# Performance work log

Hardware: AMD Instinct MI355X
Metric: run time of the kernel (lower is better)

The kernel has to match this reference:

```python
import jax, jax.numpy as jnp
from jax import lax

D_MODEL = 2048
BATCH = 4
SEQ = 2048
DEPTH = 4

GRID_W = 64
CTX_LEN = 256
N_MIXERS = 3
EPS = 1e-6
NEG_INF = -1e30

D_FF = ((8 * D_MODEL // 3 + 255) // 256) * 256

GLA_HEADS = 4
GLA_DK = D_MODEL // 2
GLA_DV = D_MODEL
GLA_DK_HEAD = GLA_DK // GLA_HEADS
GLA_DV_HEAD = GLA_DV // GLA_HEADS
GLA_RANK = 16
GLA_TAU = 16.0
GLA_CHUNK = 64
GLA_IN = 2 * GLA_DK + 2 * GLA_DV + 2 * GLA_RANK

SWA_HEAD_DIM = 64
SWA_HEADS = D_MODEL // SWA_HEAD_DIM
SWA_KV_HEADS = 4
SWA_GROUP = SWA_HEADS // SWA_KV_HEADS
SWA_WINDOW = 128
SWA_BLOCK = 128
SWA_IN = (SWA_HEADS + 2 * SWA_KV_HEADS) * SWA_HEAD_DIM
ROPE_BASE = 10000.0

GMLP_WIDTH = D_MODEL
GMLP_CHUNK = 128
GMLP_GROUPS = 16
GMLP_GROUP_DIM = GMLP_WIDTH // GMLP_GROUPS

N_A = (DEPTH + 2) // 3
N_B = (DEPTH + 1) // 3
N_C = DEPTH // 3


F32 = jnp.float32


def rmsnorm(x, g):
    xf = x.astype(F32)
    y = xf * lax.rsqrt(jnp.mean(xf * xf, axis=-1, keepdims=True) + EPS)
    return (y * g.astype(F32)).astype(x.dtype)


def layernorm(x, g, b):
    xf = x.astype(F32)
    mu = jnp.mean(xf, axis=-1, keepdims=True)
    var = jnp.mean(jnp.square(xf - mu), axis=-1, keepdims=True)
    return ((xf - mu) * lax.rsqrt(var + EPS) * g.astype(F32) + b.astype(F32)).astype(x.dtype)


def swiglu(h, w1, w3, w2):
    return (jax.nn.silu(h @ w1) * (h @ w3)) @ w2


def axial_rope_tables(n_tokens):
    rows = n_tokens // GRID_W
    quarter = SWA_HEAD_DIM // 4
    inv_freq = ROPE_BASE ** (-jnp.arange(quarter, dtype=F32) / quarter)
    row = jnp.repeat(jnp.arange(rows), GRID_W).astype(F32)
    col = jnp.tile(jnp.arange(GRID_W), rows).astype(F32)
    ang_r = row[:, None] * inv_freq
    ang_c = col[:, None] * inv_freq
    ang = jnp.concatenate([ang_r, ang_r, ang_c, ang_c], axis=-1)
    return jnp.cos(ang), jnp.sin(ang)


def apply_axial_rope(x, cos, sin):
    half, quarter = SWA_HEAD_DIM // 2, SWA_HEAD_DIM // 4

    def rot_half(a):
        return jnp.concatenate([-a[..., quarter:], a[..., :quarter]], axis=-1)

    rot = jnp.concatenate([rot_half(x[..., :half]), rot_half(x[..., half:])], axis=-1)
    return (x * cos + rot * sin).astype(x.dtype)


def gla_chunk_scan(q, k, v, g, s0):
    B, H, T, DK = q.shape
    n = T // GLA_CHUNK

    def split(a):
        return a.reshape(B, H, n, GLA_CHUNK, a.shape[-1]).transpose(2, 0, 1, 3, 4)

    mask = jnp.tril(jnp.ones((GLA_CHUNK, GLA_CHUNK), bool))[:, :, None]

    def step(s, inp):
        qc, kc, vc, gc = inp
        b = jnp.cumsum(gc.astype(F32), axis=2)
        o_inter = jnp.einsum('bhik,bhkv->bhiv', qc * jnp.exp(b), s)
        diff = b[:, :, :, None, :] - b[:, :, None, :, :]
        decay = jnp.where(mask, jnp.exp(jnp.where(mask, diff, 0.0)), 0.0)
        att = jnp.einsum('bhik,bhjk,bhijk->bhij', qc, kc, decay)
        o_intra = jnp.einsum('bhij,bhjv->bhiv', att, vc)
        b_last = b[:, :, -1:, :]
        s_new = (jnp.exp(b_last[:, :, 0, :])[..., None] * s
                 + jnp.einsum('bhjk,bhjv->bhkv', kc * jnp.exp(b_last - b), vc))
        return s_new, o_inter + o_intra

    s_fin, o = lax.scan(step, s0, (split(q), split(k), split(v), split(g)))
    return o.transpose(1, 2, 0, 3, 4).reshape(B, H, T, v.shape[-1]), s_fin


def gla_mixer(hx, hc, w_in, wa2, ba, onorm_g, wo, need_ctx):
    B, L, _ = hx.shape
    Lc = hc.shape[1]
    h = jnp.concatenate([hc, hx], axis=1)
    T = Lc + L
    p = h @ w_in
    q, k, v, og, a_f, a_b = jnp.split(
        p, [GLA_DK, 2 * GLA_DK, 2 * GLA_DK + GLA_DV, 2 * GLA_DK + 2 * GLA_DV,
            2 * GLA_DK + 2 * GLA_DV + GLA_RANK], axis=-1)

    def heads(a):
        return a.reshape(B, T, GLA_HEADS, -1).transpose(0, 2, 1, 3)

    q = heads(q) * (GLA_DK_HEAD ** -0.5)
    k, v = heads(k), heads(v)

    def log_decay(a, d):
        return heads(jax.nn.log_sigmoid((a @ wa2[d] + ba[d]).astype(F32)) / GLA_TAU)

    g_f, g_b = log_decay(a_f, 0), log_decay(a_b, 1)
    s0 = jnp.zeros((B, GLA_HEADS, GLA_DK_HEAD, GLA_DV_HEAD), F32)
    o_f, _ = gla_chunk_scan(q, k, v, g_f, s0)

    def rev(a):
        return jnp.concatenate([jnp.flip(a[:, :, :Lc], 2), jnp.flip(a[:, :, Lc:], 2)], axis=2)

    o_b, _ = gla_chunk_scan(rev(q), rev(k), rev(v), rev(g_b), s0)
    o = o_f + rev(o_b)
    o = rmsnorm(o, onorm_g.reshape(GLA_HEADS, 1, GLA_DV_HEAD))
    o = o.transpose(0, 2, 1, 3).reshape(B, T, GLA_DV).astype(hx.dtype) * jax.nn.silu(og)
    yx = o[:, Lc:] @ wo
    yc = (o[:, :Lc] @ wo) if need_ctx else None
    return yx, yc


def sink_softmax(logits, sink):
    s = jnp.broadcast_to(sink.astype(F32).reshape(SWA_KV_HEADS, SWA_GROUP, 1, 1),
                         logits.shape[:-1] + (1,))
    return jax.nn.softmax(jnp.concatenate([s, logits], axis=-1), axis=-1)[..., 1:]


def swa_mixer(hx, hc, w_in, sink, wo, cos, sin, need_ctx):
    B, L, _ = hx.shape
    Lc = hc.shape[1]
    scale = SWA_HEAD_DIM ** -0.5
    nq, nk = SWA_HEADS * SWA_HEAD_DIM, SWA_KV_HEADS * SWA_HEAD_DIM

    def proj(h):
        p = h @ w_in
        n = h.shape[1]
        q = p[..., :nq].reshape(B, n, SWA_KV_HEADS, SWA_GROUP, SWA_HEAD_DIM)
        k = p[..., nq:nq + nk].reshape(B, n, SWA_KV_HEADS, SWA_HEAD_DIM)
        v = p[..., nq + nk:].reshape(B, n, SWA_KV_HEADS, SWA_HEAD_DIM)
        return q, k, v

    qc, kc, vc = proj(hc)
    qx, kx, vx = proj(hx)
    qx = apply_axial_rope(qx, cos[:, None, None, :], sin[:, None, None, :]) * scale
    kx = apply_axial_rope(kx, cos[:, None, :], sin[:, None, :])
    qc = qc * scale

    pad = ((0, 0), (SWA_WINDOW, SWA_WINDOW), (0, 0), (0, 0))
    kx_p, vx_p = jnp.pad(kx, pad), jnp.pad(vx, pad)
    span = SWA_BLOCK + 2 * SWA_WINDOW

    def block(j):
        start = j * SWA_BLOCK
        qb = lax.dynamic_slice_in_dim(qx, start, SWA_BLOCK, axis=1)
        kb = lax.dynamic_slice_in_dim(kx_p, start, span, axis=1)
        vb = lax.dynamic_slice_in_dim(vx_p, start, span, axis=1)
        qpos = start + jnp.arange(SWA_BLOCK)
        kpos = start - SWA_WINDOW + jnp.arange(span)
        valid = ((jnp.abs(qpos[:, None] - kpos[None, :]) <= SWA_WINDOW)
                 & (kpos[None, :] >= 0) & (kpos[None, :] < L))
        lw = jnp.where(valid, jnp.einsum('bqkgd,bskd->bkgqs', qb, kb).astype(F32), NEG_INF)
        lc = jnp.einsum('bqkgd,bskd->bkgqs', qb, kc).astype(F32)
        p = sink_softmax(jnp.concatenate([lc, lw], axis=-1), sink).astype(vb.dtype)
        return (jnp.einsum('bkgqs,bskd->bqkgd', p[..., :Lc], vc)
                + jnp.einsum('bkgqs,bskd->bqkgd', p[..., Lc:], vb))

    o = lax.map(block, jnp.arange(L // SWA_BLOCK))
    o = jnp.moveaxis(o, 0, 1).reshape(B, L, nq)
    yx = o @ wo
    yc = None
    if need_ctx:
        pc = sink_softmax(jnp.einsum('bqkgd,bskd->bkgqs', qc, kc).astype(F32), sink).astype(vc.dtype)
        oc = jnp.einsum('bkgqs,bskd->bqkgd', pc, vc).reshape(B, Lc, nq)
        yc = oc @ wo
    return yx, yc


def gmlp_mixer(h, w_in, ln_g, ln_b, ws, bs, wo):
    B, T, _ = h.shape
    p = jax.nn.gelu(h @ w_in)
    u, v = p[..., :GMLP_WIDTH], p[..., GMLP_WIDTH:]
    v = layernorm(v, ln_g, ln_b)
    vg = v.reshape(B, T // GMLP_CHUNK, GMLP_CHUNK, GMLP_GROUPS, GMLP_GROUP_DIM)
    mixed = jnp.einsum('gij,bnjgc->bnigc', ws, vg) + bs.T[None, None, :, :, None]
    return (u * mixed.reshape(B, T, GMLP_WIDTH)) @ wo


def setup_inputs(seed: int = 0) -> dict:
    key = jax.random.key(seed)
    ks = jax.random.split(key, 26)
    D, F = D_MODEL, D_FF
    nrm = jax.random.normal
    return {
        "x": nrm(ks[0], (BATCH, SEQ, D), F32),
        "c": nrm(ks[1], (BATCH, D), F32),
        "ctx": nrm(ks[2], (BATCH, CTX_LEN, D), F32),
        "c_ctx": nrm(ks[3], (D,), F32),
        "ada_w": nrm(ks[4], (DEPTH, D, 6 * D), F32) * (0.5 * D ** -0.5),
        "ada_b": nrm(ks[5], (DEPTH, 6 * D), F32) * 0.02,
        "norm_g": 1.0 + 0.05 * nrm(ks[6], (DEPTH, 4, D), F32),
        "ffn_w1": nrm(ks[7], (DEPTH, D, F), F32) * D ** -0.5,
        "ffn_w3": nrm(ks[8], (DEPTH, D, F), F32) * D ** -0.5,
        "ffn_w2": nrm(ks[9], (DEPTH, F, D), F32) * F ** -0.5,
        "gla_w_in": nrm(ks[10], (N_A, D, GLA_IN), F32) * D ** -0.5,
        "gla_wa2": nrm(ks[11], (N_A, 2, GLA_RANK, GLA_DK), F32) * GLA_RANK ** -0.5,
        "gla_ba": nrm(ks[12], (N_A, 2, GLA_DK), F32) * 0.1,
        "gla_onorm_g": 1.0 + 0.05 * nrm(ks[13], (N_A, GLA_DV), F32),
        "gla_wo": nrm(ks[14], (N_A, GLA_DV, D), F32) * GLA_DV ** -0.5,
        "attn_w_in": nrm(ks[15], (N_B, D, SWA_IN), F32) * D ** -0.5,
        "attn_sink": nrm(ks[16], (N_B, SWA_HEADS), F32) * 0.5,
        "attn_wo": nrm(ks[17], (N_B, SWA_HEADS * SWA_HEAD_DIM, D), F32) * (SWA_HEADS * SWA_HEAD_DIM) ** -0.5,
        "gmlp_w_in": nrm(ks[18], (N_C, D, 2 * GMLP_WIDTH), F32) * D ** -0.5,
        "gmlp_ln_g": 1.0 + 0.05 * nrm(ks[19], (N_C, GMLP_WIDTH), F32),
        "gmlp_ln_b": 0.02 * nrm(ks[20], (N_C, GMLP_WIDTH), F32),
        "gmlp_ws": nrm(ks[21], (N_C, GMLP_GROUPS, GMLP_CHUNK, GMLP_CHUNK), F32) * GMLP_CHUNK ** -0.5,
        "gmlp_bs": 1.0 + 0.1 * nrm(ks[22], (N_C, GMLP_GROUPS, GMLP_CHUNK), F32),
        "gmlp_wo": nrm(ks[23], (N_C, GMLP_WIDTH, D), F32) * GMLP_WIDTH ** -0.5,
    }


def reference(x, c, ctx, c_ctx, ada_w, ada_b, norm_g, ffn_w1, ffn_w3, ffn_w2,
              gla_w_in, gla_wa2, gla_ba, gla_onorm_g, gla_wo,
              attn_w_in, attn_sink, attn_wo,
              gmlp_w_in, gmlp_ln_g, gmlp_ln_b, gmlp_ws, gmlp_bs, gmlp_wo):
    L = x.shape[1]
    cos, sin = axial_rope_tables(L)
    cx = ctx
    for i in range(DEPTH):
        last = i == DEPTH - 1
        kind, slot = i % N_MIXERS, i // N_MIXERS
        mod_x = (jax.nn.silu(c) @ ada_w[i] + ada_b[i])[:, None, :]
        mod_c = (jax.nn.silu(c_ctx) @ ada_w[i] + ada_b[i])[None, None, :]
        shm, scm, gm, shf, scf, gf = jnp.split(mod_x, 6, axis=-1)
        shm_c, scm_c, gm_c, shf_c, scf_c, gf_c = jnp.split(mod_c, 6, axis=-1)

        hx = rmsnorm(x, norm_g[i, 0]) * (1.0 + scm) + shm
        hc = rmsnorm(cx, norm_g[i, 0]) * (1.0 + scm_c) + shm_c
        if kind == 0:
            yx, yc = gla_mixer(hx, hc, gla_w_in[slot], gla_wa2[slot], gla_ba[slot],
                               gla_onorm_g[slot], gla_wo[slot], not last)
        elif kind == 1:
            yx, yc = swa_mixer(hx, hc, attn_w_in[slot], attn_sink[slot], attn_wo[slot],
                               cos, sin, not last)
# ... rest of the reference not shown
```

## Files before the change

kernel.hip:

```cpp
#define MK_ONE_LAUNCH 1
#include <hip/hip_runtime.h>
#include <cstdio>
#include <cstdint>

#define LAS __attribute__((address_space(3)))
#define GAS __attribute__((address_space(1)))

namespace pg8 {
#define PG8_LAS __attribute__((address_space(3)))
typedef unsigned short bf16_t;
typedef short bf16x8 __attribute__((ext_vector_type(8)));
typedef float f32x4 __attribute__((ext_vector_type(4)));
typedef float f32x2 __attribute__((ext_vector_type(2)));
typedef unsigned u32x4 __attribute__((ext_vector_type(4)));
typedef unsigned u32x2 __attribute__((ext_vector_type(2)));
constexpr int BM = 256, BK = 64, HALF = 128, HTB = HALF * BK * 2  , STAGE_BYTES = 8 * HTB, NXCD = 8, WGM = 4;

__host__ __device__ __forceinline__ int lds_byte(int r, int c) { const int st = (r >> 4) * 2 + (c >> 5), rr = r & 15, cc = c & 31, ob = rr * 64 + cc * 2; return st * 1024 + (ob ^ (((ob >> 9) & 1) << 5)); }
__host__ __device__ __forceinline__ void stage_rc(int b, int& R, int& C) { const int st = b / 1024, sb = b % 1024, swz = sb ^ (((sb >> 9) & 1) << 5); R = (st >> 1) * 16 + swz / 64; C = (st & 1) * 32 + (swz % 64) / 2; }
__host__ __device__ __forceinline__ int perm32(int rho) { const int n = rho >> 4, i = rho & 15; return 8 * (i >> 2) + 4 * n + (i & 3); }

struct Unit { int pm, pn, k0, nt, part; };
struct Gemm { const bf16_t* A; const bf16_t* Bt; int M, N, K, ldk; };

struct Sched {
    int nM, nN, nwg, G, c, skip;
    __device__ __forceinline__ void init(int nM_, int nN_, int G_, int c_, int skip_) { nM = nM_; nN = nN_; nwg = nM * nN; G = G_; c = c_; skip = skip_; one = 0; opm = 0; opn = 0; dual = 0; se = 0; so = 0; }
    int one, opm, opn;
    int dual, se, so;
    __device__ __forceinline__ void init_one(bool valid, int pm_, int pn_) { nM = nN = nwg = G = c = skip = 0; dual = 0; se = 0; so = 0; one = valid ? 1 : -1; opm = pm_; opn = pn_; }
    __device__ __forceinline__ bool next(int i, Unit& u) const {
        u.k0 = 0; u.nt = 0; u.part = -1;
        if (one) { if (one < 0 || i > 0) return false; u.pm = opm; u.pn = opn; return true; }
        if (dual && i >= 1) { if (i > 1) return false; const int sl = c & 7; u.pm = 9 * (c >> 6); u.pn = (c >> 3) & 7; u.part = sl; u.nt = (sl & 1) ? so : se; u.k0 = 64 * ((sl >> 1) * (se + so) + (sl & 1) * se); return true; }
        const long L = (long)i * G + c; if (L >= nwg) return false;
        int wgid = (int)L; { const int q = nwg / NXCD, r = nwg % NXCD, xcd = wgid % NXCD, off = wgid / NXCD; wgid = (xcd < r ? xcd * (q + 1) : r * (q + 1) + (xcd - r) * q) + off; }
        const int nig = WGM * nN, gid = wgid / nig, fm = gid * WGM, gsz = (nM - fm) < WGM ? (nM - fm) : WGM;
        int pm = fm + ((wgid % nig) % gsz); u.pn = (wgid % nig) / gsz;
        if (skip) pm = pm + (pm >> 3) + 1;
        u.pm = pm; return true;
    }
    __device__ __forceinline__ void a_ready(const Unit&) const {}
    __device__ __forceinline__ void done(const Unit&) const {}
};

typedef __bf16 bf16x2_t __attribute__((ext_vector_type(2)));
__device__ __forceinline__ unsigned cvt_pk_bf16(float lo, float hi) { const f32x2 v = {lo, hi}; const bf16x2_t b = __builtin_convertvector(v, bf16x2_t); return __builtin_bit_cast(unsigned, b); }
__device__ __forceinline__ float silu_f(float x) { return x * __builtin_amdgcn_rcpf(1.0f + __builtin_amdgcn_exp2f(-1.44269504f * x)); }
__device__ __forceinline__ float gelu_tanh_f(float x) { const float z = 0.7978845608f * (x + 0.044715f * x * x * x); return x * __builtin_amdgcn_rcpf(1.0f + __builtin_amdgcn_exp2f(-2.88539008f * z)); }
__device__ __forceinline__ u32x4 pack8(const f32x4& a, const f32x4& b) { u32x4 w; w.x = cvt_pk_bf16(a[0], a[1]); w.y = cvt_pk_bf16(a[2], a[3]); w.z = cvt_pk_bf16(b[0], b[1]); w.w = cvt_pk_bf16(b[2], b[3]); return w; }
__device__ __forceinline__ u32x2 pack4(const f32x4& a) { u32x2 w; w.x = cvt_pk_bf16(a[0], a[1]); w.y = cvt_pk_bf16(a[2], a[3]); return w; }

struct EpiF32 {
    static constexpr bool PERM = false, AFTER_DRAIN = false;
    float* C; int ldc;
    __device__ __forceinline__ void operator()(const f32x4 (&acc)[2][2][4][2], const Unit& u, int wr, int wc, int fr, int fq) const {
        const int row0 = u.pm * BM + wr * 64 + fr, col0 = u.pn * BM + wc * 32 + 4 * fq;
#pragma unroll
        for (int ai = 0; ai < 2; ++ai)
#pragma unroll
            for (int m = 0; m < 4; ++m) { float* rowp = C + (size_t)(row0 + ai * HALF + m * 16) * ldc + col0;
#pragma unroll
                for (int bj = 0; bj < 2; ++bj)
#pragma unroll
                    for (int n = 0; n < 2; ++n) *(f32x4*)(rowp + bj * HALF + n * 16) = acc[ai][bj][m][n]; }
    }
};
struct EpiY {
    static constexpr bool PERM = true, AFTER_DRAIN = false;
    bf16_t* Y; bf16_t* P; int ldc;
    __device__ __forceinline__ void operator()(const f32x4 (&acc)[2][2][4][2], const Unit& u, int wr, int wc, int fr, int fq) const {
        const int col0 = u.pn * BM + wc * 32 + 8 * fq;
        bf16_t* base; int row0;
        if (u.part >= 0) { base = P + (size_t)u.part * 1024 * ldc; row0 = (u.pm / 9) * BM + wr * 64 + fr; } else { base = Y; row0 = u.pm * BM + wr * 64 + fr; }
#pragma unroll
        for (int ai = 0; ai < 2; ++ai)
#pragma unroll
            for (int m = 0; m < 4; ++m) { bf16_t* rowp = base + (size_t)(row0 + ai * HALF + m * 16) * ldc + col0;
#pragma unroll
                for (int bj = 0; bj < 2; ++bj) *(u32x4*)(rowp + bj * HALF) = pack8(acc[ai][bj][m][0], acc[ai][bj][m][1]); }
    }
};
struct EpiUp {
    static constexpr bool PERM = true, AFTER_DRAIN = false;
    bf16_t* H; int ldc;
    __device__ __forceinline__ void operator()(const f32x4 (&acc)[2][2][4][2], const Unit& u, int wr, int wc, int fr, int fq) const {
        const int row0 = u.pm * BM + wr * 64 + fr, col0 = u.pn * HALF + wc * 32 + 8 * fq;
#pragma unroll
        for (int ai = 0; ai < 2; ++ai)
#pragma unroll
            for (int m = 0; m < 4; ++m) { bf16_t* rowp = H + (size_t)(row0 + ai * HALF + m * 16) * ldc + col0;
                f32x4 v0, v1;
#pragma unroll
                for (int j = 0; j < 4; ++j) { v0[j] = silu_f(acc[ai][0][m][0][j]) * acc[ai][1][m][0][j]; v1[j] = silu_f(acc[ai][0][m][1][j]) * acc[ai][1][m][1][j]; }
                *(u32x4*)rowp = pack8(v0, v1); }
    }
};
struct EpiGlaIn {
    static constexpr bool PERM = true, AFTER_DRAIN = false;
    bf16_t *Q, *K, *V, *OG; float* A32;
    __device__ __forceinline__ void operator()(const f32x4 (&acc)[2][2][4][2], const Unit& u, int wr, int wc, int fr, int fq) const {
        const int row0 = u.pm * BM + wr * 64 + fr, pn = u.pn;
        if (pn == 24) {
// ... 93 lines not shown
#define PG8_SB(b, h) ((4 + (b) * 2 + (h)) * HTB)
#define PG8_STAGE(bufoff, gbase, voff) do { _Pragma("unroll") for (int _i = 0; _i < 2; ++_i) \
        __builtin_amdgcn_global_load_lds((const unsigned*)((const char*)(gbase) + (voff)[_i]), (PG8_LAS unsigned*)(lds + (bufoff) + ldsw + _i * 8192), 16, 0, 0); } while (0)
#define PG8_LDA(dst, b, h) do { _Pragma("unroll") for (int m = 0; m < 4; ++m) _Pragma("unroll") for (int k = 0; k < 2; ++k) dst[m][k] = *(const PG8_LAS bf16x8*)(lds + PG8_SA(b, h) + aoff + m * 2048 + k * 1024); } while (0)
#define PG8_LDB(dst, b, h) do { _Pragma("unroll") for (int n = 0; n < 2; ++n) _Pragma("unroll") for (int k = 0; k < 2; ++k) dst[n][k] = *(const PG8_LAS bf16x8*)(lds + PG8_SB(b, h) + boff + n * 2048 + k * 1024); } while (0)
#define PG8_MMA(ai, bj, At, Bt) do { __builtin_amdgcn_s_setprio(1); _Pragma("unroll") for (int m = 0; m < 4; ++m) _Pragma("unroll") for (int n = 0; n < 2; ++n) _Pragma("unroll") for (int k = 0; k < 2; ++k) \
        acc[ai][bj][m][n] = __builtin_amdgcn_mfma_f32_16x16x32_bf16(Bt[n][k], At[m][k], acc[ai][bj][m][n], 0, 0, 0); __builtin_amdgcn_s_setprio(0); } while (0)
#define PG8_WAIT_V(n) asm volatile("s_waitcnt vmcnt(" #n ")" ::: "memory")
#define PG8_WAIT_L(n) asm volatile("s_waitcnt lgkmcnt(" #n ")" ::: "memory")
#define PG8_BAR __builtin_amdgcn_s_barrier()
#define PG8_SCHED __builtin_amdgcn_sched_barrier(0)
    Unit cur, nxt; int ui = 0;
    if (!S.next(0, cur)) return;
    f32x4 acc[2][2][4][2];
#pragma unroll
    for (int a = 0; a < 2; ++a)
#pragma unroll
        for (int b = 0; b < 2; ++b)
#pragma unroll
            for (int m = 0; m < 4; ++m)
#pragma unroll
                for (int n = 0; n < 2; ++n) acc[a][b][m][n] = (f32x4){0.f, 0.f, 0.f, 0.f};
    bf16x8 At[4][2], B0[2][2], B1[2][2];
    const char* cA = (const char*)g.A + (size_t)cur.pm * tstep + (size_t)cur.k0 * 2; const char* cB = (const char*)g.Bt + (size_t)cur.pn * tstep + (size_t)cur.k0 * 2;
    S.a_ready(cur);
    if constexpr (SP2) {
        PG8_STAGE(PG8_SB(0, 0), cB, voffB); PG8_STAGE(PG8_SB(0, 1), cB + hstep, voffB); PG8_STAGE(PG8_SA(0, 0), cA, voffA); PG8_STAGE(PG8_SA(0, 1), cA + hstep, voffA);
        if (wr == 1) PG8_BAR;
        PG8_WAIT_V(2); PG8_BAR;
        PG8_STAGE(PG8_SB(1, 0), cB + kstep, voffB); PG8_STAGE(PG8_SA(1, 0), cA + kstep, voffA); PG8_STAGE(PG8_SB(1, 1), cB + hstep + kstep, voffB);
        PG8_WAIT_V(6); PG8_BAR;
    } else {
        PG8_STAGE(PG8_SB(0, 0), cB, voffB); PG8_STAGE(PG8_SA(0, 0), cA, voffA); PG8_STAGE(PG8_SB(0, 1), cB + hstep, voffB); PG8_STAGE(PG8_SA(0, 1), cA + hstep, voffA);
        if (wr == 1) PG8_BAR;
        PG8_WAIT_V(4); PG8_BAR;
        PG8_STAGE(PG8_SB(1, 0), cB + kstep, voffB); PG8_STAGE(PG8_SA(1, 0), cA + kstep, voffA); PG8_STAGE(PG8_SB(1, 1), cB + hstep + kstep, voffB);
        PG8_WAIT_V(6); PG8_BAR;
    }
    for (;;) {
        const bool has_next = S.next(ui + 1, nxt);
        const char* nA = has_next ? (const char*)g.A + (size_t)nxt.pm * tstep + (size_t)nxt.k0 * 2 : cA; const char* nB = has_next ? (const char*)g.Bt + (size_t)nxt.pn * tstep + (size_t)nxt.k0 * 2 : cB;
        const int unt = cur.nt ? cur.nt : nt;
        for (int t = 0; t < unt; t += 2) {
            const bool last = (t == unt - 2);
            const char* a1 = cA + (size_t)(t + 1) * kstep;
            const char* a2 = last ? nA : cA + (size_t)(t + 2) * kstep; const char* b2 = last ? nB : cB + (size_t)(t + 2) * kstep;
            const char* a3 = a2 + kstep; const char* b3 = b2 + kstep;
            if (last && has_next) S.a_ready(nxt);
            if constexpr (SP2) {
            PG8_LDB(B0, 0, 0); PG8_LDB(B1, 0, 1); PG8_SCHED; PG8_LDA(At, 0, 0); PG8_STAGE(PG8_SA(1, 1), a1 + hstep, voffA);
            PG8_WAIT_V(8); PG8_WAIT_L(0); PG8_BAR; PG8_MMA(0, 0, At, B0); PG8_MMA(0, 1, At, B1); PG8_BAR; PG8_SCHED;
            PG8_LDA(At, 0, 1); PG8_STAGE(PG8_SB(0, 0), b2, voffB); PG8_STAGE(PG8_SB(0, 1), b2 + hstep, voffB); PG8_STAGE(PG8_SA(0, 0), a2, voffA);
            PG8_WAIT_V(8); PG8_WAIT_L(0); PG8_BAR; PG8_MMA(1, 0, At, B0); PG8_MMA(1, 1, At, B1); PG8_BAR; PG8_SCHED;
            PG8_LDB(B0, 1, 0); PG8_LDB(B1, 1, 1); PG8_SCHED; PG8_LDA(At, 1, 0); PG8_STAGE(PG8_SA(0, 1), a2 + hstep, voffA);
            PG8_WAIT_V(8); PG8_WAIT_L(0); PG8_BAR; PG8_MMA(0, 0, At, B0); PG8_MMA(0, 1, At, B1); PG8_BAR; PG8_SCHED;
            PG8_LDA(At, 1, 1); PG8_STAGE(PG8_SB(1, 0), b3, voffB); PG8_STAGE(PG8_SB(1, 1), b3 + hstep, voffB); PG8_STAGE(PG8_SA(1, 0), a3, voffA);
            PG8_WAIT_V(8); PG8_WAIT_L(0); PG8_BAR; PG8_MMA(1, 0, At, B0); PG8_MMA(1, 1, At, B1); PG8_BAR; PG8_SCHED;
            } else {
            PG8_LDB(B0, 0, 0); PG8_SCHED; PG8_LDA(At, 0, 0); PG8_STAGE(PG8_SA(1, 1), a1 + hstep, voffA);
            PG8_WAIT_L(8); PG8_BAR; PG8_WAIT_L(0); PG8_MMA(0, 0, At, B0); PG8_BAR; PG8_SCHED;
            PG8_LDB(B1, 0, 1); PG8_STAGE(PG8_SB(0, 0), b2, voffB);
            PG8_BAR; PG8_WAIT_L(0); PG8_MMA(0, 1, At, B1); PG8_BAR;
            PG8_LDA(At, 0, 1); PG8_STAGE(PG8_SA(0, 0), a2, voffA);
            PG8_BAR; PG8_WAIT_L(0); PG8_MMA(1, 0, At, B0); PG8_BAR; PG8_SCHED;
            PG8_STAGE(PG8_SB(0, 1), b2 + hstep, voffB);
            PG8_WAIT_V(6); PG8_BAR; PG8_MMA(1, 1, At, B1); PG8_BAR;
            PG8_LDB(B0, 1, 0); PG8_SCHED; PG8_LDA(At, 1, 0); PG8_STAGE(PG8_SA(0, 1), a2 + hstep, voffA);
// ... 233 lines not shown
        else { r -= 32 * 40; src = OPQF(a.in[17]); N = D; nblk = 32; dst = (bf16*)(ws + WS_SWAW + SWAW_WO); } }
    else {
        if (r < 32 * 64) { src = OPQF(a.in[18]); N = GM_N; nblk = 64; dst = (bf16*)(ws + WS_GMW); }
        else { r -= 32 * 64; src = OPQF(a.in[23]); N = D; nblk = 32; dst = (bf16*)(ws + WS_GMW + GMW_WO); } }
    const int kb = r / nblk, nb = r - kb * nblk, k0 = 64 * kb, n0 = 64 * nb;
    const int drow0 = dmode == 0 ? n0 : ((n0 >> 7) * 256 + (dmode - 1) * 128 + (n0 & 127));
    p0_transpose_item(src, K, N, dst, drow0, k0, n0, scr, lane);
}
__device__ __forceinline__ void tr_pull(const Args& a, LAS unsigned char* lds, int wave, int lane, int until, int max_batches) {
    gu32* ctr = (gu32*)(OPQ(a.ws) + WS_CTL) + CW_STEAL;
    LAS float* scr = (LAS float*)(lds + wave * 16640);
    volatile LAS unsigned* bc = (volatile LAS unsigned*)(lds + MISC_OFF);
    if (until > N_TR_ITEMS) until = N_TR_ITEMS;
    for (int k = 0; k < max_batches; ++k) {
        __syncthreads();
        if (threadIdx.x == 0) { unsigned v = 0xffffffffu; if ((int)__hip_atomic_load(ctr, RLX_AGENT) < until) v = __hip_atomic_fetch_add(ctr, 16u, RLX_AGENT); bc[0] = v; }
        __syncthreads();
        const unsigned base = bc[0];
        if (base == 0xffffffffu || (int)base >= N_TR_ITEMS) break;
#pragma unroll 1
        for (int q = 0; q < 2; ++q) { const int it = (int)base + 8 * q + wave; if (it < N_TR_ITEMS) tr_do_item(a, it, scr, lane); }
    }
}
__device__ __forceinline__ void adaln_unit(const Args& a, LAS unsigned char* lds, int tid, int wave, int lane, int l, int cb) {
    LAS float* SL = (LAS float*)lds;
    LAS float* PART = (LAS float*)(lds + 40960);
    const float* cvec = OPQF(a.in[1]); const float* cctx = OPQF(a.in[3]); const float* ada_w = OPQF(a.in[4]); const float* ada_b = OPQF(a.in[5]);
    float* MOD = (float*)(OPQ(a.ws) + WS_MOD);
    __syncthreads();
    for (int e = tid; e < 5 * D; e += NTHREADS) { const int mi = e / D, k = e - mi * D; const float cv = mi < 4 ? cvec[mi * D + k] : cctx[k]; SL[e] = cv / (1.0f + expf(-cv)); }
    __syncthreads();
    {
        const bool on = lane < 48;
        f32x4 acc[5];
#pragma unroll
        for (int mi = 0; mi < 5; ++mi) acc[mi] = (f32x4){0.f, 0.f, 0.f, 0.f};
        const float* wp = ada_w + ((size_t)l * D + 256 * wave) * (6 * D) + 192 * cb + 4 * (on ? lane : 0);
        const LAS float* sl = SL + 256 * wave;
#pragma unroll 2
        for (int k4 = 0; k4 < 256; k4 += 8) {
            f32x4 wv[8];
#pragma unroll
            for (int q = 0; q < 8; ++q) wv[q] = *(const GAS f32x4*)(wp + (size_t)(k4 + q) * (6 * D));
#pragma unroll
            for (int mi = 0; mi < 5; ++mi) { const f32x4 s4 = *(const LAS f32x4*)(sl + mi * D + k4), s5 = *(const LAS f32x4*)(sl + mi * D + k4 + 4);
#pragma unroll
// ... 47 lines not shown
        for (int r = r0; r < r0 + nr; ++r) {
            const int b = r / TT, t = r - b * TT, mi = t < LC ? 4 : b;
            if (mi != cur) { cur = mi; const float* mod = MOD + (size_t)mi * (6 * D); f32x4 g[8], sc[8];
                load_row8(ng, lane, g); load_row8(mod + D, lane, sc); load_row8(mod, lane, cC);
#pragma unroll
                for (int j = 0; j < 8; ++j) cB[j] = g[j] * (1.0f + sc[j]); }
            f32x4 x[8]; load_row8(input_row(OPQF(a.in[0]), OPQF(a.in[2]), r), lane, x);
            const float rs = 1.0f / sqrtf(wave_sum(sumsq8(x)) * (1.0f / D) + EPS);
#pragma unroll
            for (int j = 0; j < 8; ++j) x[j] = x[j] * rs * cB[j] + cC[j];
            store_h8(HA + (size_t)r * D, lane, x);
        }
    }
}
__device__ __forceinline__ void load_xrow(const float* fin, const bf16* Xb, bool from_input, int lane, f32x4 (&x)[8]) {
    if (from_input) load_row8(fin, lane, x);
    else {
#pragma unroll
        for (int j = 0; j < 8; ++j) { const u32x2 w = *(const GAS u32x2*)(Xb + (64 * j + lane) * 4); x[j] = (f32x4){bflo(w.x), bfhi(w.x), bflo(w.y), bfhi(w.y)}; } }
}
template <int WHICH> __device__ __forceinline__ void resid_phase(const Args& a, int l, LAS unsigned char* lds, int tid, int wave, int lane, int wg, int G) {
    const float* MOD = (const float*)(OPQ(a.ws) + WS_MOD); const float* ng = OPQF(a.in[6]);
    bf16* X = (bf16*)(OPQ(a.ws) + WS_X); const bf16* Y = (const bf16*)(OPQ(a.ws) + WS_Y); bf16* HA = (bf16*)(OPQ(a.ws) + WS_HA);
    const bf16* YP = (const bf16*)(OPQ(a.ws) + WS_YP); const float* xin = OPQF(a.in[0]); const float* cin = OPQF(a.in[2]);
    const bool last = (l == DEPTH - 1), final_out = last && WHICH == 1, from_input = (l == 0 && WHICH == 0);
    LAS float* PAR = (LAS float*)lds;
    for (int rb = wg; rb < 256; rb += G) {
        const int bb = (rb * 36) / TT;
        __syncthreads();
#pragma unroll
        for (int slot = 0; slot < 2; ++slot) { const int mi = slot ? bb : 4; const float* mod = MOD + (size_t)(l * 5 + mi) * (6 * D);
            const f32x4 gt = *(const GAS f32x4*)(mod + (WHICH ? 5 : 2) * D + 4 * tid), gy = *(const GAS f32x4*)(ng + (size_t)(l * 4 + (WHICH ? 3 : 1)) * D + 4 * tid);
            *(LAS f32x4*)(PAR + (slot * 3 + 0) * D + 4 * tid) = gt * gy;
            if (!final_out) { const float* gn = WHICH ? ng + (size_t)((l + 1) * 4) * D : ng + (size_t)(l * 4 + 2) * D;
                const float* modn = WHICH ? MOD + (size_t)((l + 1) * 5 + mi) * (6 * D) : mod;
                const f32x4 g = *(const GAS f32x4*)(gn + 4 * tid), sc = *(const GAS f32x4*)(modn + (WHICH ? 1 : 4) * D + 4 * tid), sh = *(const GAS f32x4*)(modn + (WHICH ? 0 : 3) * D + 4 * tid);
                *(LAS f32x4*)(PAR + (slot * 3 + 1) * D + 4 * tid) = g * (1.0f + sc); *(LAS f32x4*)(PAR + (slot * 3 + 2) * D + 4 * tid) = sh; } }
        __syncthreads();
        int r0, nr; wave_rows(rb, wave, r0, nr);
        f32x4 x[8], xn[8]; u32x2 yb[8], ybn[8];
        { const int r = r0; const int b = r / TT, t = r - b * TT;
          load_xrow(from_input ? input_row(xin, cin, r) : nullptr, X + (size_t)r * D, from_input, lane, x);
          if (t >= LC) {
#pragma unroll
              for (int j = 0; j < 8; ++j) yb[j] = *(const GAS u32x2*)(Y + (size_t)r * D + (64 * j + lane) * 4); } }
#pragma unroll 1
        for (int r = r0; r < r0 + nr; ++r) {
            const int b = r / TT, t = r - b * TT;
            if (r + 1 < r0 + nr) { const int rn = r + 1, bn = rn / TT, tn = rn - bn * TT;
                load_xrow(from_input ? input_row(xin, cin, rn) : nullptr, X + (size_t)rn * D, from_input, lane, xn);
                if (tn >= LC) {
#pragma unroll
                    for (int j = 0; j < 8; ++j) ybn[j] = *(const GAS u32x2*)(Y + (size_t)rn * D + (64 * j + lane) * 4); } }
            if (!(last && t < LC)) {
            const LAS float* par = PAR + (t < LC ? 0 : 3 * D);
            f32x4 y[8];
            if (t < LC) { const bf16* yp = YP + (size_t)(b * LC + t) * D;
#pragma unroll
                for (int j = 0; j < 8; ++j) y[j] = (f32x4){0.f, 0.f, 0.f, 0.f};
#pragma unroll
                for (int sl = 0; sl < 8; ++sl) {
#pragma unroll
                    for (int j = 0; j < 8; ++j) { const u32x2 w = *(const GAS u32x2*)(yp + (size_t)sl * (NB * LC) * D + (64 * j + lane) * 4); y[j] += (f32x4){bflo(w.x), bfhi(w.x), bflo(w.y), bfhi(w.y)}; } } }
            else {
#pragma unroll
                for (int j = 0; j < 8; ++j) y[j] = (f32x4){bflo(yb[j].x), bfhi(yb[j].x), bflo(yb[j].y), bfhi(yb[j].y)}; }
            const float rs = 1.0f / sqrtf(wave_sum(sumsq8(y)) * (1.0f / D) + EPS);
#pragma unroll
            for (int j = 0; j < 8; ++j) x[j] = x[j] + *(const LAS f32x4*)(par + (64 * j + lane) * 4) * (y[j] * rs);
            if (final_out) { float* xd = a.out + ((size_t)b * SEQ + (t - LC)) * D;
#pragma unroll
                for (int j = 0; j < 8; ++j) *(GAS f32x4*)(xd + (64 * j + lane) * 4) = x[j]; }
            else {
                store_h8(X + (size_t)r * D, lane, x);
                const float rs2 = 1.0f / sqrtf(wave_sum(sumsq8(x)) * (1.0f / D) + EPS);
#pragma unroll
                for (int j = 0; j < 8; ++j) x[j] = x[j] * rs2 * *(const LAS f32x4*)(par + D + (64 * j + lane) * 4) + *(const LAS f32x4*)(par + 2 * D + (64 * j + lane) * 4);
                store_h8(HA + (size_t)r * D, lane, x);
            }
            }
#pragma unroll
            for (int j = 0; j < 8; ++j) { x[j] = xn[j]; yb[j] = ybn[j]; }
        }
    }
}

// ... 434 lines not shown
#define DUP_PHASE (-1)
#endif
#define REPS(p) for (int rep_ = 0; rep_ < (((p) == DUP_PHASE) ? 2 : 1); ++rep_)
constexpr int N_PHASES = 2 + 9 * DEPTH;
__host__ __device__ constexpr bool phase_exists(int p) { if (p < 2) return true; const int q = (p - 2) % 9, kind = ((p - 2) / 9) % 3; return !((q == 2 && kind == 1) || (q == 3 && kind != 0)); }

__global__ void __launch_bounds__(NTHREADS, 2) trunk_fwd(Args args) {
    extern __shared__ __attribute__((aligned(16))) unsigned char lds_raw[];
    LAS unsigned char* lds = (LAS unsigned char*)lds_raw;
    const int wave = __builtin_amdgcn_readfirstlane((int)threadIdx.x >> 6);
#define FRESH_WS() unsigned char* ws = args.ws; asm volatile("" : "+s"(ws))
#define FRESH_TID() int tid_f = threadIdx.x; asm volatile("" : "+v"(tid_f)); const int tid = tid_f, lane = tid & 63; (void)lane
    const int G = gridDim.x, wg = blockIdx.x;
    const int gw = wg * NWAVES + wave, ngw = G * NWAVES;
    unsigned char* ws = args.ws;
    gu32* ctl = (gu32*)(OPQ(args.ws) + WS_CTL);
    for (int u = threadIdx.x; u < (LDS_BYTES - LDSCTL_OFF) / 4; u += NTHREADS) ((LAS unsigned*)(lds + LDSCTL_OFF))[u] = 0u;
    __syncthreads();
    XcdBarrier bar = xcd_barrier_post((unsigned*)(ctl + CW_BAR), (volatile LAS unsigned*)(lds + MISC_OFF) + 8);
    const int lo = args.ph_lo, hi = args.ph_hi;
#define IN(k) (lo <= (k) && (k) < hi)
#define PULL(until, quota) do { int tp_ = threadIdx.x; asm volatile("" : "+v"(tp_)); tr_pull(args, lds, wave, tp_ & 63, (until), (quota)); } while (0)
#define LIGHT(nunits) (((nunits) % G) != 0 && wg >= ((nunits) % G))
#define SEAM(k) do { if ((k) + 1 < hi) { XcdBarrier bl = bar; asm volatile("" : "+s"(bl.bar)); xcd_barrier(bl); } } while (0)

    if (IN(0) && SITE(8)) { FRESH_TID(); REPS(0) { if (wg < 64) adaln_unit(args, lds, tid, wave, lane, 0, wg); if (wg == G - 1) p0_rope(args, tid); tr_pull(args, lds, wave, lane, PROLOGUE_UNTIL, 1 << 20); __syncthreads(); } SEAM(0); }
    if (IN(1) && SITE(8)) { FRESH_TID(); norm0_phase(args, wave, lane, wg, G); SEAM(1); }

    const pg8::bf16_t* HA = (const pg8::bf16_t*)(OPQ(args.ws) + WS_HA);
#pragma unroll 1
    for (int l = 0; l < DEPTH; ++l) {
        const int base = 2 + 9 * l, kind = l % 3, slot = l / 3;
        const bool last = (l == DEPTH - 1);
        if (IN(base + 0)) { REPS(base + 0) {
            if (kind == 0) {
                pg8::Gemm g{HA, (const pg8::bf16_t*)(OPQ(args.ws) + WS_GLAW + slot * GLAW_STRIDE), M, GLA_NP, D, D}; pg8::Sched S; S.init(M / 256, GLA_NP / 256, G, wg, 0);
                pg8::EpiGlaIn E{(pg8::bf16_t*)(OPQ(args.ws) + WS_MIX + MIX_GQ), (pg8::bf16_t*)(OPQ(args.ws) + WS_MIX + MIX_GK), (pg8::bf16_t*)(OPQ(args.ws) + WS_MIX + MIX_GV), (pg8::bf16_t*)(OPQ(args.ws) + WS_MIX + MIX_GOG), (float*)(OPQ(args.ws) + WS_A32)};
                if (SITE(0)) pg8::gemm_phase<pg8::EpiGlaIn, pg8::Sched, true, true>(lds, g, S, E);
            } else if (kind == 1) {
                pg8::Gemm g{HA, (const pg8::bf16_t*)(OPQ(args.ws) + WS_SWAW), M, SWA_N, D, D}; pg8::Sched S; S.init(M / 256, SWA_N / 256, G, wg, 0);
                pg8::EpiSwaIn E{(pg8::bf16_t*)(OPQ(args.ws) + WS_MIX + MIX_SQ), (pg8::bf16_t*)(OPQ(args.ws) + WS_MIX + MIX_SK), (pg8::bf16_t*)(OPQ(args.ws) + WS_MIX + MIX_SV), (const float*)(OPQ(args.ws) + WS_ROPE), (const float*)(OPQ(args.ws) + WS_ROPE) + 1024};
                if (SITE(1)) pg8::gemm_phase<pg8::EpiSwaIn, pg8::Sched, true, true>(lds, g, S, E);
            } else {
                pg8::Gemm g{HA, (const pg8::bf16_t*)(OPQ(args.ws) + WS_GMW), M, GM_N, D, D}; pg8::Sched S; S.init(M / 256, GM_N / 256, G, wg, 0);
                pg8::EpiGmlpIn E{(pg8::bf16_t*)(OPQ(args.ws) + WS_MIX + MIX_U), (pg8::bf16_t*)(OPQ(args.ws) + WS_MIX + MIX_V)};
                if (SITE(2)) pg8::gemm_phase<pg8::EpiGmlpIn, pg8::Sched, true, true>(lds, g, S, E);
            }
            { const int nun = 36 * (kind == 0 ? GLA_NP / 256 : (kind == 1 ? SWA_N / 256 : GM_N / 256)); if (LIGHT(nun)) { const int li = wg - (nun % G); if (!last && li < 64) { FRESH_TID(); adaln_unit(args, lds, tid, wave, lane, l + 1, li); } PULL(tr_need(base + 6 + REACH), Q_IN); } }
            } SEAM(base + 0);
        }
        if (IN(base + 1)) { FRESH_TID(); REPS(base + 1) {
            if (kind == 0) gla_prep_phase(args, slot, lds, tid, wave, lane, wg, G);
            else if (kind == 1) swa_attn_phase(args, last, lds, tid, wave, lane, wg, G);
            else gmlp_stats_phase(args, last, lane, gw, ngw);
            __syncthreads(); } SEAM(base + 1);
        }
        if (IN(base + 2) && kind != 1) { FRESH_TID(); REPS(base + 2) {
            if (kind == 0) gla_scan_phase(args, lds, tid, wave, lane, wg, G);
            else gmlp_spatial_phase(args, last, lds, tid, wave, lane, wg, G);
            __syncthreads(); } SEAM(base + 2);
        }
        if (IN(base + 3) && kind == 0) { FRESH_TID(); REPS(base + 3) {
            gla_onorm_phase(args, slot, last, lane, gw, ngw);
            __syncthreads(); } SEAM(base + 3);
        }
        if (IN(base + 4)) { REPS(base + 4) {
            const size_t wo = kind == 0 ? WS_GLAW + slot * GLAW_STRIDE + GLAW_WO : (kind == 1 ? WS_SWAW + SWAW_WO : WS_GMW + GMW_WO);
            { pg8::Gemm g{HA, (const pg8::bf16_t*)(OPQ(args.ws) + wo), M, D, D, D}; pg8::Sched S; S.init(32, D / 256, G, wg, 1); if (!last) { S.dual = 1; S.se = 4; S.so = 4; }
              pg8::EpiY E{(pg8::bf16_t*)(OPQ(args.ws) + WS_Y), (pg8::bf16_t*)(OPQ(args.ws) + WS_YP), D};
              if (SITE(3)) pg8::gemm_phase<pg8::EpiY, pg8::Sched, true, true>(lds, g, S, E); }
            } SEAM(base + 4);
        }
        if (IN(base + 5)) { FRESH_TID(); if (SITE(7)) resid_phase<0>(args, l, lds, tid, wave, lane, wg, G); PULL(tr_need(base + 6), 1 << 20); SEAM(base + 5); }
        if (IN(base + 6)) { REPS(base + 6) {
            pg8::Gemm g{HA, (const pg8::bf16_t*)(OPQ(args.ws) + WS_FFNW + l * FFNW_STRIDE), M, 2 * FF, D, D}; pg8::Sched S; S.init(last ? 32 : 36, 2 * FF / 256, G, wg, last ? 1 : 0);
            pg8::EpiUp E{(pg8::bf16_t*)(OPQ(args.ws) + WS_HFF), FF};
            if (SITE(4)) pg8::gemm_phase<pg8::EpiUp, pg8::Sched, true, true>(lds, g, S, E);
            PULL(tr_need(base + 7), 1 << 20);
            } SEAM(base + 6);
        }
        if (IN(base + 7)) { REPS(base + 7) {
            { pg8::Gemm g{(const pg8::bf16_t*)(OPQ(args.ws) + WS_HFF), (const pg8::bf16_t*)(OPQ(args.ws) + WS_FFNW + l * FFNW_STRIDE + FFNW_W2), M, D, FF, FF}; pg8::Sched S; S.init(32, D / 256, G, wg, 1);
              if (!last) { S.dual = 1; S.se = 12; S.so = 10; }
              pg8::EpiY E{(pg8::bf16_t*)(OPQ(args.ws) + WS_Y), (pg8::bf16_t*)(OPQ(args.ws) + WS_YP), D};
              if (SITE(5)) pg8::gemm_phase<pg8::EpiY, pg8::Sched, true, true>(lds, g, S, E); }
            } SEAM(base + 7);
        }
        if (IN(base + 8)) { FRESH_TID(); if (SITE(7)) resid_phase<1>(args, l, lds, tid, wave, lane, wg, G); if (!last) PULL(tr_need(base + 9), 1 << 20); SEAM(base + 8); }
    }
#undef IN
#undef SEAM
}

#ifndef MK_ONE_LAUNCH
#define MK_ONE_LAUNCH 0
#endif
extern "C" void kernel_launch(void* const* d_in, const int* in_sizes, int n_in, void* d_out, int out_size, void* d_ws, size_t ws_size, hipStream_t stream) {
    static int grid = 0;
    if (grid == 0) {
        if (n_in != 24 || out_size != NB * SEQ * D || ws_size < WS_END) { fprintf(stderr, "kernel_launch: unexpected problem (n_in %d, out %d, ws %zu); nothing launched\n", n_in, out_size, ws_size); grid = -1; return; }
        int dev = 0, cus = 0, per_cu = 0;
        if (hipGetDevice(&dev) != hipSuccess || hipDeviceGetAttribute(&cus, hipDeviceAttributeMultiprocessorCount, dev) != hipSuccess) { grid = -1; return; }
        if (hipFuncSetAttribute((const void*)trunk_fwd, hipFuncAttributeMaxDynamicSharedMemorySize, LDS_BYTES) != hipSuccess) { fprintf(stderr, "kernel_launch: hipFuncSetAttribute failed\n"); grid = -1; return; }
        if (hipOccupancyMaxActiveBlocksPerMultiprocessor(&per_cu, (const void*)trunk_fwd, NTHREADS, LDS_BYTES) != hipSuccess || per_cu < 1) { fprintf(stderr, "kernel_launch: occupancy query says %d\n", per_cu); }
        (void)hipGetLastError();
        grid = cus;
    }
    if (grid < 0) return;
// ... 19 lines not shown
```

Baseline: 4.624 ms.

## Split context-row GEMMs into 4-way K-split fp32 passes and steal work at barriers

Replaces the dual-schedule context tile handling (8 K-slices with bf16 partials) with a second pass where 128 workgroups each compute a 4-way K-split of the context tiles, writing fp32 partials that the residual phase sums. Idle workgroups pull prefetch/transpose items after the GEMMs, and the grid barriers now let waiting workgroups steal transpose work while spinning. The intent is to cut barrier idle time and load imbalance around the context rows. The cost is extra fp32 partial traffic, a second serialized GEMM pass, and more complex barrier logic.

```diff
diff --git a/kernel.hip b/kernel.hip
--- a/kernel.hip
+++ b/kernel.hip
@@ -1,4 +1,7 @@
 #define MK_ONE_LAUNCH 1
+#define Q_IN 0
+#define Q_WO 0
+#define Q_DN 0
 #include <hip/hip_runtime.h>
 #include <cstdio>
 #include <cstdint>
@@ -20,19 +23,16 @@
 __host__ __device__ __forceinline__ void stage_rc(int b, int& R, int& C) { const int st = b / 1024, sb = b % 1024, swz = sb ^ (((sb >> 9) & 1) << 5); R = (st >> 1) * 16 + swz / 64; C = (st & 1) * 32 + (swz % 64) / 2; }
 __host__ __device__ __forceinline__ int perm32(int rho) { const int n = rho >> 4, i = rho & 15; return 8 * (i >> 2) + 4 * n + (i & 3); }
 
-struct Unit { int pm, pn, k0, nt, part; };
+struct Unit { int pm, pn; };
 struct Gemm { const bf16_t* A; const bf16_t* Bt; int M, N, K, ldk; };
 
 struct Sched {
     int nM, nN, nwg, G, c, skip;
-    __device__ __forceinline__ void init(int nM_, int nN_, int G_, int c_, int skip_) { nM = nM_; nN = nN_; nwg = nM * nN; G = G_; c = c_; skip = skip_; one = 0; opm = 0; opn = 0; dual = 0; se = 0; so = 0; }
+    __device__ __forceinline__ void init(int nM_, int nN_, int G_, int c_, int skip_) { nM = nM_; nN = nN_; nwg = nM * nN; G = G_; c = c_; skip = skip_; one = 0; opm = 0; opn = 0; }
     int one, opm, opn;
-    int dual, se, so;
-    __device__ __forceinline__ void init_one(bool valid, int pm_, int pn_) { nM = nN = nwg = G = c = skip = 0; dual = 0; se = 0; so = 0; one = valid ? 1 : -1; opm = pm_; opn = pn_; }
+    __device__ __forceinline__ void init_one(bool valid, int pm_, int pn_) { nM = nN = nwg = G = c = skip = 0; one = valid ? 1 : -1; opm = pm_; opn = pn_; }
     __device__ __forceinline__ bool next(int i, Unit& u) const {
-        u.k0 = 0; u.nt = 0; u.part = -1;
         if (one) { if (one < 0 || i > 0) return false; u.pm = opm; u.pn = opn; return true; }
-        if (dual && i >= 1) { if (i > 1) return false; const int sl = c & 7; u.pm = 9 * (c >> 6); u.pn = (c >> 3) & 7; u.part = sl; u.nt = (sl & 1) ? so : se; u.k0 = 64 * ((sl >> 1) * (se + so) + (sl & 1) * se); return true; }
         const long L = (long)i * G + c; if (L >= nwg) return false;
         int wgid = (int)L; { const int q = nwg / NXCD, r = nwg % NXCD, xcd = wgid % NXCD, off = wgid / NXCD; wgid = (xcd < r ? xcd * (q + 1) : r * (q + 1) + (xcd - r) * q) + off; }
         const int nig = WGM * nN, gid = wgid / nig, fm = gid * WGM, gsz = (nM - fm) < WGM ? (nM - fm) : WGM;
@@ -68,17 +68,24 @@
 };
 struct EpiY {
     static constexpr bool PERM = true, AFTER_DRAIN = false;
-    bf16_t* Y; bf16_t* P; int ldc;
+    bf16_t* Y; float* P; int ldc;
     __device__ __forceinline__ void operator()(const f32x4 (&acc)[2][2][4][2], const Unit& u, int wr, int wc, int fr, int fq) const {
-        const int col0 = u.pn * BM + wc * 32 + 8 * fq;
-        bf16_t* base; int row0;
-        if (u.part >= 0) { base = P + (size_t)u.part * 1024 * ldc; row0 = (u.pm / 9) * BM + wr * 64 + fr; } else { base = Y; row0 = u.pm * BM + wr * 64 + fr; }
-#pragma unroll
-        for (int ai = 0; ai < 2; ++ai)
-#pragma unroll
-            for (int m = 0; m < 4; ++m) { bf16_t* rowp = base + (size_t)(row0 + ai * HALF + m * 16) * ldc + col0;
-#pragma unroll
-                for (int bj = 0; bj < 2; ++bj) *(u32x4*)(rowp + bj * HALF) = pack8(acc[ai][bj][m][0], acc[ai][bj][m][1]); }
+        const int row0 = u.pm * BM + wr * 64 + fr, col0 = u.pn * BM + wc * 32 + 8 * fq;
+        if (P) {
+#pragma unroll
+            for (int ai = 0; ai < 2; ++ai)
+#pragma unroll
+                for (int m = 0; m < 4; ++m) { float* rowp = P + (ptrdiff_t)(row0 + ai * HALF + m * 16) * ldc + col0;
+#pragma unroll
+                    for (int bj = 0; bj < 2; ++bj) { *(f32x4*)(rowp + bj * HALF) = acc[ai][bj][m][0]; *(f32x4*)(rowp + bj * HALF + 4) = acc[ai][bj][m][1]; } }
+        } else {
+#pragma unroll
+            for (int ai = 0; ai < 2; ++ai)
+#pragma unroll
+                for (int m = 0; m < 4; ++m) { bf16_t* rowp = Y + (size_t)(row0 + ai * HALF + m * 16) * ldc + col0;
+#pragma unroll
+                    for (int bj = 0; bj < 2; ++bj) *(u32x4*)(rowp + bj * HALF) = pack8(acc[ai][bj][m][0], acc[ai][bj][m][1]); }
+        }
     }
 };
 struct EpiUp {
@@ -218,7 +225,7 @@
 #pragma unroll
                 for (int n = 0; n < 2; ++n) acc[a][b][m][n] = (f32x4){0.f, 0.f, 0.f, 0.f};
     bf16x8 At[4][2], B0[2][2], B1[2][2];
-    const char* cA = (const char*)g.A + (size_t)cur.pm * tstep + (size_t)cur.k0 * 2; const char* cB = (const char*)g.Bt + (size_t)cur.pn * tstep + (size_t)cur.k0 * 2;
+    const char* cA = (const char*)g.A + (size_t)cur.pm * tstep; const char* cB = (const char*)g.Bt + (size_t)cur.pn * tstep;
     S.a_ready(cur);
     if constexpr (SP2) {
         PG8_STAGE(PG8_SB(0, 0), cB, voffB); PG8_STAGE(PG8_SB(0, 1), cB + hstep, voffB); PG8_STAGE(PG8_SA(0, 0), cA, voffA); PG8_STAGE(PG8_SA(0, 1), cA + hstep, voffA);
@@ -235,10 +242,9 @@
     }
     for (;;) {
         const bool has_next = S.next(ui + 1, nxt);
-        const char* nA = has_next ? (const char*)g.A + (size_t)nxt.pm * tstep + (size_t)nxt.k0 * 2 : cA; const char* nB = has_next ? (const char*)g.Bt + (size_t)nxt.pn * tstep + (size_t)nxt.k0 * 2 : cB;
-        const int unt = cur.nt ? cur.nt : nt;
-        for (int t = 0; t < unt; t += 2) {
-            const bool last = (t == unt - 2);
+        const char* nA = has_next ? (const char*)g.A + (size_t)nxt.pm * tstep : cA; const char* nB = has_next ? (const char*)g.Bt + (size_t)nxt.pn * tstep : cB;
+        for (int t = 0; t < nt; t += 2) {
+            const bool last = (t == nt - 2);
             const char* a1 = cA + (size_t)(t + 1) * kstep;
             const char* a2 = last ? nA : cA + (size_t)(t + 2) * kstep; const char* b2 = last ? nB : cB + (size_t)(t + 2) * kstep;
             const char* a3 = a2 + kstep; const char* b3 = b2 + kstep;
@@ -518,6 +524,54 @@
         for (int q = 0; q < 2; ++q) { const int it = (int)base + 8 * q + wave; if (it < N_TR_ITEMS) tr_do_item(a, it, scr, lane); }
     }
 }
+__device__ __forceinline__ void xcd_barrier_steal(const XcdBarrier& b, const Args& a, LAS unsigned char* lds, int wave, int lane) {
+    asm volatile("s_waitcnt vmcnt(0)" ::: "memory");
+    __syncthreads();
+    volatile LAS unsigned* bc = (volatile LAS unsigned*)(lds + MISC_OFF);
+    LAS float* scr = (LAS float*)(lds + wave * 16640);
+    unsigned gen = 0u; bool waiter = false;
+    if (threadIdx.x == 0) {
+        unsigned* bar = b.bar;
+        __builtin_amdgcn_s_waitcnt(0);
+        unsigned nloc = b.st[0], nx = b.st[1];
+        if (nloc == 0u) { xcd_barrier_complete(bar, b.x, nloc, nx); b.st[0] = nloc; b.st[1] = nx; }
+        const unsigned old = xb_add(&bar[XB_XSUB(b.x)], 1u);
+        gen = old / nloc;
+        if (old + 1u == (gen + 1u) * nloc) {
+            __builtin_amdgcn_fence(__ATOMIC_RELEASE, "agent");
+            asm volatile("s_waitcnt vmcnt(0)" ::: "memory");
+            const unsigned og = xb_add(&bar[XB_TOP], 1u);
+            const unsigned tg = og / nx;
+            if (og + 1u == (tg + 1u) * nx) xb_add(&bar[XB_TOPGEN], 1u);
+            else XB_SPIN(xb_ld(&bar[XB_TOPGEN]) == tg, bar);
+            __builtin_amdgcn_fence(__ATOMIC_ACQUIRE, "agent");
+            xb_add(&bar[XB_XGEN(b.x)], 1u);
+            asm volatile("s_waitcnt vmcnt(0)" ::: "memory");
+        } else waiter = true;
+    }
+#pragma unroll 1
+    for (;;) {
+        if (threadIdx.x == 0) {
+            unsigned v = 0xffffffffu;
+            if (waiter) {
+                unsigned* bar = b.bar;
+                gu32* ctr = (gu32*)(OPQ(a.ws) + WS_CTL) + CW_STEAL;
+                if (xb_ld(&bar[XB_XGEN(b.x)]) == gen) {
+                    if ((int)__hip_atomic_load(ctr, RLX_AGENT) < N_TR_ITEMS) v = __hip_atomic_fetch_add(ctr, 8u, RLX_AGENT);
+                    if ((int)v >= N_TR_ITEMS || v == 0xffffffffu) { v = 0xffffffffu; XB_SPIN(xb_ld(&bar[XB_XGEN(b.x)]) == gen, bar); }
+                }
+                if (v == 0xffffffffu) { __builtin_amdgcn_fence(__ATOMIC_ACQUIRE, "agent"); asm volatile("s_waitcnt vmcnt(0)" ::: "memory"); }
+            }
+            bc[0] = v;
+        }
+        __syncthreads();
+        const unsigned base = bc[0];
+        if (base == 0xffffffffu) break;
+        { const int it = (int)base + wave; if (it < N_TR_ITEMS) tr_do_item(a, it, scr, lane); }
+        __syncthreads();
+    }
+    __syncthreads();
+}
 __device__ __forceinline__ void adaln_unit(const Args& a, LAS unsigned char* lds, int tid, int wave, int lane, int l, int cb) {
     LAS float* SL = (LAS float*)lds;
     LAS float* PART = (LAS float*)(lds + 40960);
@@ -611,7 +665,7 @@
 template <int WHICH> __device__ __forceinline__ void resid_phase(const Args& a, int l, LAS unsigned char* lds, int tid, int wave, int lane, int wg, int G) {
     const float* MOD = (const float*)(OPQ(a.ws) + WS_MOD); const float* ng = OPQF(a.in[6]);
     bf16* X = (bf16*)(OPQ(a.ws) + WS_X); const bf16* Y = (const bf16*)(OPQ(a.ws) + WS_Y); bf16* HA = (bf16*)(OPQ(a.ws) + WS_HA);
-    const bf16* YP = (const bf16*)(OPQ(a.ws) + WS_YP); const float* xin = OPQF(a.in[0]); const float* cin = OPQF(a.in[2]);
+    const float* YP = (const float*)(OPQ(a.ws) + WS_YP); const float* xin = OPQF(a.in[0]); const float* cin = OPQF(a.in[2]);
     const bool last = (l == DEPTH - 1), final_out = last && WHICH == 1, from_input = (l == 0 && WHICH == 0);
     LAS float* PAR = (LAS float*)lds;
     for (int rb = wg; rb < 256; rb += G) {
@@ -644,13 +698,11 @@
             if (!(last && t < LC)) {
             const LAS float* par = PAR + (t < LC ? 0 : 3 * D);
             f32x4 y[8];
-            if (t < LC) { const bf16* yp = YP + (size_t)(b * LC + t) * D;
-#pragma unroll
-                for (int j = 0; j < 8; ++j) y[j] = (f32x4){0.f, 0.f, 0.f, 0.f};
-#pragma unroll
-                for (int sl = 0; sl < 8; ++sl) {
-#pragma unroll
-                    for (int j = 0; j < 8; ++j) { const u32x2 w = *(const GAS u32x2*)(yp + (size_t)sl * (NB * LC) * D + (64 * j + lane) * 4); y[j] += (f32x4){bflo(w.x), bfhi(w.x), bflo(w.y), bfhi(w.y)}; } } }
+            if (t < LC) { const float* yp = YP + (size_t)(b * LC + t) * D; load_row8(yp, lane, y);
+#pragma unroll
+                for (int sl = 1; sl < 4; ++sl) { f32x4 pp[8]; load_row8(yp + (size_t)sl * (NB * LC) * D, lane, pp);
+#pragma unroll
+                    for (int j = 0; j < 8; ++j) y[j] += pp[j]; } }
             else {
 #pragma unroll
                 for (int j = 0; j < 8; ++j) y[j] = (f32x4){bflo(yb[j].x), bfhi(yb[j].x), bflo(yb[j].y), bfhi(yb[j].y)}; }
@@ -1131,7 +1183,12 @@
 #define IN(k) (lo <= (k) && (k) < hi)
 #define PULL(until, quota) do { int tp_ = threadIdx.x; asm volatile("" : "+v"(tp_)); tr_pull(args, lds, wave, tp_ & 63, (until), (quota)); } while (0)
 #define LIGHT(nunits) (((nunits) % G) != 0 && wg >= ((nunits) % G))
-#define SEAM(k) do { if ((k) + 1 < hi) { XcdBarrier bl = bar; asm volatile("" : "+s"(bl.bar)); xcd_barrier(bl); } } while (0)
+#ifndef STEAL_SEAMS
+#define STEAL_SEAMS 1
+#endif
+#define SEAM_PLAIN(k) do { if ((k) + 1 < hi) { XcdBarrier bl = bar; asm volatile("" : "+s"(bl.bar)); xcd_barrier(bl); } } while (0)
+#define SEAM_STEAL(k) do { if ((k) + 1 < hi) { XcdBarrier bl = bar; asm volatile("" : "+s"(bl.bar)); int ts_ = threadIdx.x; asm volatile("" : "+v"(ts_)); xcd_barrier_steal(bl, args, lds, wave, ts_ & 63); } } while (0)
+#define SEAM(k) do { if (STEAL_SEAMS) SEAM_STEAL(k); else SEAM_PLAIN(k); } while (0)
 
     if (IN(0) && SITE(8)) { FRESH_TID(); REPS(0) { if (wg < 64) adaln_unit(args, lds, tid, wave, lane, 0, wg); if (wg == G - 1) p0_rope(args, tid); tr_pull(args, lds, wave, lane, PROLOGUE_UNTIL, 1 << 20); __syncthreads(); } SEAM(0); }
     if (IN(1) && SITE(8)) { FRESH_TID(); norm0_phase(args, wave, lane, wg, G); SEAM(1); }
@@ -1175,9 +1232,15 @@
         }
         if (IN(base + 4)) { REPS(base + 4) {
             const size_t wo = kind == 0 ? WS_GLAW + slot * GLAW_STRIDE + GLAW_WO : (kind == 1 ? WS_SWAW + SWAW_WO : WS_GMW + GMW_WO);
-            { pg8::Gemm g{HA, (const pg8::bf16_t*)(OPQ(args.ws) + wo), M, D, D, D}; pg8::Sched S; S.init(32, D / 256, G, wg, 1); if (!last) { S.dual = 1; S.se = 4; S.so = 4; }
-              pg8::EpiY E{(pg8::bf16_t*)(OPQ(args.ws) + WS_Y), (pg8::bf16_t*)(OPQ(args.ws) + WS_YP), D};
-              if (SITE(3)) pg8::gemm_phase<pg8::EpiY, pg8::Sched, true, true>(lds, g, S, E); }
+#pragma unroll 1
+            for (int pass = 0; pass < (last ? 1 : 2); ++pass) {
+                pg8::Gemm g{HA, (const pg8::bf16_t*)(OPQ(args.ws) + wo), M, D, D, D}; pg8::Sched S; S.init(32, D / 256, G, wg, 1);
+                pg8::EpiY E{(pg8::bf16_t*)(OPQ(args.ws) + WS_Y), nullptr, D};
+                if (pass) { const int cp = wg >> 5, sl = wg & 3, Ks = D / 4; g.A += sl * Ks; g.Bt += sl * Ks; g.K = Ks; S.init_one(wg < 128, 9 * cp, (wg >> 2) & 7);
+                    E.P = (float*)(OPQ(args.ws) + WS_YP) + (ptrdiff_t)sl * (NB * LC) * D + (ptrdiff_t)(cp - 9 * cp) * 256 * D; }
+                if (SITE(3)) pg8::gemm_phase<pg8::EpiY, pg8::Sched, true, true>(lds, g, S, E);
+            }
+            if (!last && wg >= 128) PULL(tr_need(base + 6 + REACH), Q_WO);
             } SEAM(base + 4);
         }
         if (IN(base + 5)) { FRESH_TID(); if (SITE(7)) resid_phase<0>(args, l, lds, tid, wave, lane, wg, G); PULL(tr_need(base + 6), 1 << 20); SEAM(base + 5); }
@@ -1189,10 +1252,15 @@
             } SEAM(base + 6);
         }
         if (IN(base + 7)) { REPS(base + 7) {
-            { pg8::Gemm g{(const pg8::bf16_t*)(OPQ(args.ws) + WS_HFF), (const pg8::bf16_t*)(OPQ(args.ws) + WS_FFNW + l * FFNW_STRIDE + FFNW_W2), M, D, FF, FF}; pg8::Sched S; S.init(32, D / 256, G, wg, 1);
-              if (!last) { S.dual = 1; S.se = 12; S.so = 10; }
-              pg8::EpiY E{(pg8::bf16_t*)(OPQ(args.ws) + WS_Y), (pg8::bf16_t*)(OPQ(args.ws) + WS_YP), D};
-              if (SITE(5)) pg8::gemm_phase<pg8::EpiY, pg8::Sched, true, true>(lds, g, S, E); }
+#pragma unroll 1
+            for (int pass = 0; pass < (last ? 1 : 2); ++pass) {
+                pg8::Gemm g{(const pg8::bf16_t*)(OPQ(args.ws) + WS_HFF), (const pg8::bf16_t*)(OPQ(args.ws) + WS_FFNW + l * FFNW_STRIDE + FFNW_W2), M, D, FF, FF}; pg8::Sched S; S.init(32, D / 256, G, wg, 1);
+                pg8::EpiY E{(pg8::bf16_t*)(OPQ(args.ws) + WS_Y), nullptr, D};
+                if (pass) { const int cp = wg >> 5, sl = wg & 3, Ks = FF / 4; g.A += sl * Ks; g.Bt += sl * Ks; g.K = Ks; S.init_one(wg < 128, 9 * cp, (wg >> 2) & 7);
+                    E.P = (float*)(OPQ(args.ws) + WS_YP) + (ptrdiff_t)sl * (NB * LC) * D + (ptrdiff_t)(cp - 9 * cp) * 256 * D; }
+                if (SITE(5)) pg8::gemm_phase<pg8::EpiY, pg8::Sched, true, true>(lds, g, S, E);
+            }
+            if (!last && wg >= 128) PULL(tr_need(base + 9), Q_DN);
             } SEAM(base + 7);
         }
         if (IN(base + 8)) { FRESH_TID(); if (SITE(7)) resid_phase<1>(args, l, lds, tid, wave, lane, wg, G); if (!last) PULL(tr_need(base + 9), 1 << 20); SEAM(base + 8); }
```

New measurement: 4.325 ms. 6.5% less time.
